# Optimization experiments

Hardware: AMD Instinct MI355X
Metric: run time of the kernel (lower is better)

Reference implementation:

```python
"""Two layers of a hybrid diffusion / flow-matching backbone over latent tokens with an un-noised context prefix.

Each layer: adaLN-modulated RMSNorm -> parallel head groups (bidirectional multi-scale retention |
bidirectional gated linear attention) that share one combined input projection and one output projection ->
gated residual; adaLN-modulated RMSNorm -> squared-ReLU MLP -> gated residual. Context tokens pass through the
same weights, are modulated by c_ctx, and read only context; each latent scan starts from the final context
state of the same direction.

Inputs:  x (BATCH, SEQ, D_MODEL), c (BATCH, D_MODEL), ctx (BATCH, CTX_LEN, D_MODEL), c_ctx (D_MODEL,),
         per-layer weights stacked on a leading DEPTH axis.
Output:  (BATCH, SEQ, D_MODEL) latent stream after the final RMSNorm.
"""
import jax
import jax.numpy as jnp
from jax import lax
import numpy as np

D_MODEL = 1024
BATCH = 8
SEQ = 4096
DEPTH = 2

GRID_W = 64
CTX_LEN = 256
N_RET_HEADS = 4
RET_HEAD_DIM = 128
N_GLA_HEADS = 4
GLA_KEY_DIM = 64
GLA_VAL_DIM = 128
GLA_GATE_RANK = 16
GLA_GATE_NORM = 16.0
D_FF = 4 * D_MODEL
CHUNK = 64
ROPE_BASE = 10000.0
LN2 = 0.6931471805599453
EPS = 1e-6

RET_W = N_RET_HEADS * RET_HEAD_DIM
GLA_K = N_GLA_HEADS * GLA_KEY_DIM
GLA_V = N_GLA_HEADS * GLA_VAL_DIM
MIX_W = RET_W + GLA_V
IN_SPLITS = (RET_W, RET_W, RET_W, RET_W, GLA_K, GLA_K, GLA_V, GLA_V, GLA_GATE_RANK, GLA_GATE_RANK)
IN_W = 4 * RET_W + 2 * GLA_K + 2 * GLA_V + 2 * GLA_GATE_RANK


def rmsnorm(x, g):
    xf = x.astype(jnp.float32)
    y = xf * lax.rsqrt(jnp.mean(xf * xf, axis=-1, keepdims=True) + EPS)
    return (y * g.astype(jnp.float32)).astype(x.dtype)


def head_layernorm(o):
    of = o.astype(jnp.float32)
    mu = jnp.mean(of, axis=-1, keepdims=True)
    var = jnp.mean(jnp.square(of - mu), axis=-1, keepdims=True)
    return ((of - mu) * lax.rsqrt(var + EPS)).astype(o.dtype)


def modulate(h, shift, scale):
    return h * (1.0 + scale) + shift


def to_heads(t, n_heads):
    b, l, _ = t.shape
    return t.reshape(b, l, n_heads, -1).transpose(0, 2, 1, 3)


def from_heads(t):
    b, h, l, d = t.shape
    return t.transpose(0, 2, 1, 3).reshape(b, l, h * d)


def grid_positions(n_rows):
    row = jnp.repeat(jnp.arange(n_rows), GRID_W).astype(jnp.float32)
    col = jnp.tile(jnp.arange(GRID_W), n_rows).astype(jnp.float32)
    return row, col


def rotary_2d(t, row_pos, col_pos):
    d = t.shape[-1]
    half = d // 2
    nf = half // 2
    inv = ROPE_BASE ** (-jnp.arange(nf, dtype=jnp.float32) / nf)

    def rot(u, p):
        ang = p[:, None] * inv[None, :]
        cos, sin = jnp.cos(ang), jnp.sin(ang)
        u1, u2 = u[..., :nf], u[..., nf:]
        return jnp.concatenate([u1 * cos - u2 * sin, u1 * sin + u2 * cos], axis=-1)

    tf = t.astype(jnp.float32)
    out = jnp.concatenate([rot(tf[..., :half], row_pos), rot(tf[..., half:], col_pos)], axis=-1)
    return out.astype(t.dtype)


def chunked_gated_linear_attention(q, k, v, log_a, s0, strict):
    """Chunkwise-recurrent gated linear attention.
    State: S_t = diag(a_t) S_{t-1} + k_t^T v_t.
    inclusive: o_t = q_t S_t ; strict: o_t = (q_t * a_t) S_{t-1}.
    q, k (B,H,L,dk); v (B,H,L,dv); log_a (B,H,L,dg) with dg in {1, dk}; s0 (B,H,dk,dv).
    """
    b_, h_, l_, _ = q.shape
    dv = v.shape[-1]
    n_chunks = l_ // CHUNK
    f32 = jnp.float32

    def blocks(t):
        return t.astype(f32).reshape(b_, h_, n_chunks, CHUNK, t.shape[-1]).transpose(2, 0, 1, 3, 4)

    qs, ks, vs, gs = blocks(q), blocks(k), blocks(v), blocks(log_a)
    mask = jnp.tril(jnp.ones((CHUNK, CHUNK), dtype=bool), -1 if strict else 0)

    def step(s, blk):
        qc, kc, vc, gc = blk
        cum = jnp.cumsum(gc, axis=-2)
        cum_last = cum[..., -1:, :]
        q_dec = qc * jnp.exp(cum)
        k_inv = kc * jnp.exp(-cum)
        k_end = kc * jnp.exp(cum_last - cum)
        scores = jnp.where(mask, jnp.einsum('bhtd,bhsd->bhts', q_dec, k_inv), 0.0)
        o = jnp.einsum('bhts,bhsv->bhtv', scores, vc) + jnp.einsum('bhtd,bhdv->bhtv', q_dec, s)
        s_new = jnp.exp(cum_last[..., 0, :])[..., :, None] * s + jnp.einsum('bhsd,bhsv->bhdv', k_end, vc)
        return s_new, o

    s_fin, o = lax.scan(step, s0.astype(f32), (qs, ks, vs, gs))
    o = o.transpose(1, 2, 0, 3, 4).reshape(b_, h_, l_, dv)
    return o.astype(v.dtype), s_fin


def bidirectional_scan(lat_in, ctx_in):
    """Forward (inclusive) + backward (strict) scans; context scans start from zero state and read only
    context; each latent scan starts from the final context state of its own direction."""
    q, k, v, a_f, a_b = lat_in
    cq, ck, cv, ca_f, ca_b = ctx_in
    b_, h_, _, dk = q.shape
    dv = v.shape[-1]
    zero = jnp.zeros((b_, h_, dk, dv), jnp.float32)

    def flip(t):
        return jnp.flip(t, axis=2)

    c_f, s_f = chunked_gated_linear_attention(cq, ck, cv, ca_f, zero, False)
    x_f, _ = chunked_gated_linear_attention(q, k, v, a_f, s_f, False)
    c_b, s_b = chunked_gated_linear_attention(flip(cq), flip(ck), flip(cv), flip(ca_b), zero, True)
    x_b, _ = chunked_gated_linear_attention(flip(q), flip(k), flip(v), flip(a_b), s_b, True)
    return x_f + flip(x_b), c_f + flip(c_b)


def project_in(h, w_in):
    offsets = np.cumsum(np.array(IN_SPLITS))[:-1].tolist()
    return jnp.split(h @ w_in, offsets, axis=-1)


def gla_log_gate(d, up, ub):
    return jax.nn.log_sigmoid((d @ up + ub).astype(jnp.float32)) / GLA_GATE_NORM


def hybrid_mixer(h, hc, w_in, ret_decay, gate_up, gate_b, gla_norm_g, row_pos, col_pos, need_ctx):
    lat = project_in(h, w_in)
    cx = project_in(hc, w_in)
    log_gamma = jnp.log1p(-jnp.exp(ret_decay.astype(jnp.float32)))

    def retention_inputs(parts, rotate):
        q = to_heads(parts[0], N_RET_HEADS) * (RET_HEAD_DIM ** -0.5)
        k = to_heads(parts[1], N_RET_HEADS)
        if rotate:
            q = rotary_2d(q, row_pos, col_pos)
            k = rotary_2d(k, row_pos, col_pos)
        v = to_heads(parts[2], N_RET_HEADS)
        shape = q.shape[:3] + (1,)
        a_f = jnp.broadcast_to(log_gamma[0][None, :, None, None], shape)
        a_b = jnp.broadcast_to(log_gamma[1][None, :, None, None], shape)
        return q, k, v, a_f, a_b

    def gla_inputs(parts):
        q = to_heads(parts[4], N_GLA_HEADS) * (GLA_KEY_DIM ** -0.5)
        k = to_heads(parts[5], N_GLA_HEADS)
        v = to_heads(parts[6], N_GLA_HEADS)
        a_f = to_heads(gla_log_gate(parts[8], gate_up[0], gate_b[0]), N_GLA_HEADS)
        a_b = to_heads(gla_log_gate(parts[9], gate_up[1], gate_b[1]), N_GLA_HEADS)
        return q, k, v, a_f, a_b

    r_lat, r_ctx = bidirectional_scan(retention_inputs(lat, True), retention_inputs(cx, False))
    g_lat, g_ctx = bidirectional_scan(gla_inputs(lat), gla_inputs(cx))

    def merge(r, g, parts):
        ret = from_heads(head_layernorm(r)) * jax.nn.silu(parts[3])
        gla = from_heads(rmsnorm(g, gla_norm_g)) * jax.nn.silu(parts[7])
        return jnp.concatenate([ret, gla], axis=-1)

    y_lat = merge(r_lat, g_lat, lat)
    y_ctx = merge(r_ctx, g_ctx, cx) if need_ctx else None
    return y_lat, y_ctx


def squared_relu_mlp(h, w1, w2):
    return jnp.square(jax.nn.relu(h @ w1)) @ w2


def setup_inputs(seed: int = 0) -> dict:
    key = jax.random.key(seed)
    ks = jax.random.split(key, 17)
    f32 = jnp.float32

    def nrm(k, shape, s):
        return jax.random.normal(k, shape, f32) * s

    heads = jnp.arange(N_RET_HEADS, dtype=f32)
    base = jnp.stack([-(5.0 + heads) * LN2, -(5.5 + heads) * LN2], axis=0)
    ret_decay = base[None] + nrm(ks[8], (DEPTH, 2, N_RET_HEADS), 0.01)
    return {
        'x': nrm(ks[0], (BATCH, SEQ, D_MODEL), 1.0),
        'c': nrm(ks[1], (BATCH, D_MODEL), 1.0),
        'ctx': nrm(ks[2], (BATCH, CTX_LEN, D_MODEL), 1.0),
        'c_ctx': nrm(ks[3], (D_MODEL,), 1.0),
        'ada_w': nrm(ks[4], (DEPTH, D_MODEL, 6 * D_MODEL), 0.5 * D_MODEL ** -0.5),
        'ada_b': nrm(ks[5], (DEPTH, 6 * D_MODEL), 0.02),
        'norm1_g': 1.0 + nrm(ks[6], (DEPTH, D_MODEL), 0.02),
        'w_in': nrm(ks[7], (DEPTH, D_MODEL, IN_W), D_MODEL ** -0.5),
        'ret_decay': ret_decay,
        'gla_gate_up': nrm(ks[9], (DEPTH, 2, GLA_GATE_RANK, GLA_K), GLA_GATE_RANK ** -0.5),
        'gla_gate_b': nrm(ks[10], (DEPTH, 2, GLA_K), 0.1),
        'gla_norm_g': 1.0 + nrm(ks[11], (DEPTH, GLA_VAL_DIM), 0.02),
        'w_out': nrm(ks[12], (DEPTH, MIX_W, D_MODEL), MIX_W ** -0.5),
        'norm2_g': 1.0 + nrm(ks[13], (DEPTH, D_MODEL), 0.02),
        'w_mlp1': nrm(ks[14], (DEPTH, D_MODEL, D_FF), D_MODEL ** -0.5),
        'w_mlp2': nrm(ks[15], (DEPTH, D_FF, D_MODEL), D_FF ** -0.5),
        'final_g': 1.0 + nrm(ks[16], (D_MODEL,), 0.02),
    }


def reference(x, c, ctx, c_ctx, ada_w, ada_b, norm1_g, w_in, ret_decay, gla_gate_up, gla_gate_b,
              gla_norm_g, w_out, norm2_g, w_mlp1, w_mlp2, final_g):
    n_rows = x.shape[1] // GRID_W
    row_pos, col_pos = grid_positions(n_rows)
    silu_c = jax.nn.silu(c)
    silu_cc = jax.nn.silu(c_ctx)
    for layer in range(DEPTH):
        need_ctx = layer < DEPTH - 1
        mod_x = silu_c @ ada_w[layer] + ada_b[layer]
        mod_c = silu_cc @ ada_w[layer] + ada_b[layer]
        sh1, sc1, g1, sh2, sc2, g2 = [m[:, None, :] for m in jnp.split(mod_x, 6, axis=-1)]
        csh1, csc1, cg1, csh2, csc2, cg2 = jnp.split(mod_c, 6, axis=-1)

        hx = modulate(rmsnorm(x, norm1_g[layer]), sh1, sc1)
        hc = modulate(rmsnorm(ctx, norm1_g[layer]), csh1, csc1)
        mx, mc = hybrid_mixer(hx, hc, w_in[layer], ret_decay[layer], gla_gate_up[layer], gla_gate_b[layer],
                              gla_norm_g[layer], row_pos, col_pos, need_ctx)
        x = x + g1 * (mx @ w_out[layer])
        hx = modulate(rmsnorm(x, norm2_g[layer]), sh2, sc2)
        x = x + g2 * squared_relu_mlp(hx, w_mlp1[layer], w_mlp2[layer])

        if need_ctx:
            ctx = ctx + cg1 * (mc @ w_out[layer])
            hc = modulate(rmsnorm(ctx, norm2_g[layer]), csh2, csc2)
            ctx = ctx + cg2 * squared_relu_mlp(hc, w_mlp1[layer], w_mlp2[layer])
    return rmsnorm(x, final_g)
```

## Files before the change

kernel.hip:

```cpp
#include <hip/hip_runtime.h>
#include <hip/hip_cooperative_groups.h>
#include <cstdio>
namespace cg = cooperative_groups;

#ifndef MULTI
#define MULTI 0
#endif

#define LAS __attribute__((address_space(3)))
typedef unsigned short bf16_t;
typedef short bf16x8 __attribute__((ext_vector_type(8)));
typedef float f32x4 __attribute__((ext_vector_type(4)));
typedef unsigned u32x2 __attribute__((ext_vector_type(2)));
typedef unsigned u32x4 __attribute__((ext_vector_type(4)));

constexpr int DM = 1024, NB = 8, SEQ = 4096, CTXL = 256, NLAT = NB * SEQ, NCTX = NB * CTXL, MTOT = NLAT + NCTX;
constexpr int INW = 3616, INWP = 3840, DFF = 4096;
constexpr int NPHASE = 18;
constexpr int LDS_BYTES = 131072;

constexpr size_t WS_WIN = 0;
constexpr size_t WS_WOUT = WS_WIN + (size_t)2 * INWP * DM * 2;
constexpr size_t WS_W1 = WS_WOUT + (size_t)2 * DM * DM * 2;
constexpr size_t WS_W2 = WS_W1 + (size_t)2 * DFF * DM * 2;
constexpr size_t WS_MOD = WS_W2 + (size_t)2 * DM * DFF * 2;
constexpr size_t WS_TAB = WS_MOD + (size_t)2 * 9 * 6 * DM * 4;
constexpr size_t WS_XCTX = WS_TAB + (size_t)2 * 2048 * 4;
constexpr size_t WS_H = WS_XCTX + (size_t)NCTX * DM * 4;
constexpr size_t WS_P = WS_H + (size_t)MTOT * DM * 2;
constexpr size_t WS_OB = WS_P + (size_t)MTOT * INW * 2;
constexpr size_t WS_END = WS_OB + (size_t)MTOT * DM * 2;
static_assert((size_t)MTOT * DFF * 2 <= WS_END - WS_P, "hmlp alias");
static_assert(WS_END <= (size_t)536870912, "ws");

struct Params {
    const float* x; const float* c; const float* ctx; const float* c_ctx; const float* ada_w; const float* ada_b; const float* norm1_g;
    const float* w_in; const float* ret_decay; const float* gate_up; const float* gate_b; const float* gla_norm_g; const float* w_out;
    const float* norm2_g; const float* w_mlp1; const float* w_mlp2; const float* final_g;
    float* out; unsigned char* ws; int ph_lo, ph_hi;
};

typedef float f32x2_t __attribute__((ext_vector_type(2)));
typedef __bf16 bf16x2_t __attribute__((ext_vector_type(2)));
__device__ __forceinline__ unsigned cvt_pk_bf16(float lo, float hi) { f32x2_t v = {lo, hi}; bf16x2_t b = __builtin_convertvector(v, bf16x2_t); return __builtin_bit_cast(unsigned, b); }
__device__ __forceinline__ bf16_t f2bf(float f) { return (bf16_t)(cvt_pk_bf16(f, 0.f) & 0xffffu); }
__device__ __forceinline__ float bf2f(short b) { return __uint_as_float(((unsigned)(unsigned short)b) << 16); }
__device__ __forceinline__ int otid() { int t = threadIdx.x; asm volatile("" : "+v"(t)); return t; }
__device__ __forceinline__ float silu_f(float v) { return v / (1.f + __expf(-v)); }

namespace pg8 {
constexpr int BM = 256, BK = 64, HALF = 128, HTB = HALF * BK * 2, STAGE_BYTES = 8 * HTB, NXCD = 8, WGM = 8;
__host__ __device__ __forceinline__ int lds_byte(int r, int c) { const int st = (r >> 4) * 2 + (c >> 5), rr = r & 15, cc = c & 31, ob = rr * 64 + cc * 2; return st * 1024 + (ob ^ (((ob >> 9) & 1) << 5)); }
__host__ __device__ __forceinline__ void stage_rc(int b, int& R, int& C) { const int st = b / 1024, sb = b % 1024, swz = sb ^ (((sb >> 9) & 1) << 5); R = (st >> 1) * 16 + swz / 64; C = (st & 1) * 32 + (swz % 64) / 2; }
__host__ __device__ __forceinline__ int perm32(int rho) { const int n = rho >> 4, i = rho & 15; return 8 * (i >> 2) + 4 * n + (i & 3); }
struct Unit { int pm, pn; };
struct Gemm { const bf16_t* A; const bf16_t* Bt; int M, N, K; };
struct StaticOrder {
    int nM, nN, nwg, G, c;
    __host__ __device__ void init(int M, int N, int G_, int c_) { nM = M / BM; nN = N / BM; nwg = nM * nN; G = G_; c = c_; }
    __host__ __device__ bool next(int i, Unit& u) const {
        const long L = (long)i * G + c; if (L >= nwg) return false;
        int wgid = (int)L; { const int q = nwg / NXCD, r = nwg % NXCD, xcd = wgid % NXCD, off = wgid / NXCD; wgid = (xcd < r ? xcd * (q + 1) : r * (q + 1) + (xcd - r) * q) + off; }
        const int nig = WGM * nN, gid = wgid / nig, fm = gid * WGM, gsz = (nM - fm) < WGM ? (nM - fm) : WGM;
        u.pm = fm + ((wgid % nig) % gsz); u.pn = (wgid % nig) / gsz; return true;
    }
    __device__ __forceinline__ void a_ready(const Unit&) const {}
    __device__ __forceinline__ void done(const Unit&) const {}
};

template <class Epi, class Sched>
__device__ __forceinline__ void gemm_phase(LAS unsigned char* lds, const Gemm g, const Sched& S, const Epi& E) {
    const int tid = otid(), wid = __builtin_amdgcn_readfirstlane(tid >> 6), lane = tid & 63, wr = wid >> 2, wc = wid & 3, fr = lane & 15, fq = lane >> 4;
    const int K = g.K, nt = K / BK;
    unsigned voffA[2], voffB[2];
#pragma unroll
    for (int i = 0; i < 2; ++i) { int R, C; stage_rc(tid * 16 + i * 8192, R, C); const int Rb = Epi::PERM ? ((R & ~31) + perm32(R & 31)) : R;
        voffA[i] = (unsigned)(R * K + C) * 2u; voffB[i] = (unsigned)(Rb * K + C) * 2u; }
    const size_t kstep = (size_t)(BK * 2);
    const size_t hstep = (size_t)HALF * K * 2;
    const size_t tstep = 2 * hstep;
    const unsigned ldsw = (unsigned)wid * 1024u;
    const int aoff = lds_byte(wr * 64 + fr, fq * 8), boff = lds_byte(wc * 32 + fr, fq * 8);
#define PG8_SA(b, h) (((b) * 2 + (h)) * HTB)
#define PG8_SB(b, h) ((4 + (b) * 2 + (h)) * HTB)
#define PG8_STAGE(bufoff, gbase, voff) do { _Pragma("unroll") for (int _i = 0; _i < 2; ++_i) \
        __builtin_amdgcn_global_load_lds((const unsigned*)((const char*)(gbase) + (voff)[_i]), (LAS unsigned*)(lds + (bufoff) + ldsw + _i * 8192), 16, 0, 0); } while (0)
#define PG8_LDA(dst, b, h) do { _Pragma("unroll") for (int m = 0; m < 4; ++m) _Pragma("unroll") for (int k = 0; k < 2; ++k) dst[m][k] = *(const LAS bf16x8*)(lds + PG8_SA(b, h) + aoff + m * 2048 + k * 1024); } while (0)
#define PG8_LDB(dst, b, h) do { _Pragma("unroll") for (int n = 0; n < 2; ++n) _Pragma("unroll") for (int k = 0; k < 2; ++k) dst[n][k] = *(const LAS bf16x8*)(lds + PG8_SB(b, h) + boff + n * 2048 + k * 1024); } while (0)
#define PG8_MMA(ai, bj, At, Bt) do { __builtin_amdgcn_s_setprio(1); _Pragma("unroll") for (int m = 0; m < 4; ++m) _Pragma("unroll") for (int n = 0; n < 2; ++n) _Pragma("unroll") for (int k = 0; k < 2; ++k) \
        acc[ai][bj][m][n] = __builtin_amdgcn_mfma_f32_16x16x32_bf16(Bt[n][k], At[m][k], acc[ai][bj][m][n], 0, 0, 0); __builtin_amdgcn_s_setprio(0); } while (0)
#define PG8_WAIT_V(n) asm volatile("s_waitcnt vmcnt(" #n ")" ::: "memory")
#define PG8_WAIT_L(n) asm volatile("s_waitcnt lgkmcnt(" #n ")" ::: "memory")
#define PG8_BAR __builtin_amdgcn_s_barrier()
#define PG8_SCHED __builtin_amdgcn_sched_barrier(0)
    Unit cur, nxt; int ui = 0;
    if (!S.next(0, cur)) return;
    f32x4 acc[2][2][4][2];
#pragma unroll
    for (int a = 0; a < 2; ++a)
#pragma unroll
        for (int b = 0; b < 2; ++b)
#pragma unroll
            for (int m = 0; m < 4; ++m)
#pragma unroll
                for (int n = 0; n < 2; ++n) acc[a][b][m][n] = (f32x4){0.f, 0.f, 0.f, 0.f};
    bf16x8 At[4][2], B0[2][2], B1[2][2];
    const char* cA = (const char*)g.A + (size_t)cur.pm * tstep; const char* cB = (const char*)g.Bt + (size_t)cur.pn * tstep;
    S.a_ready(cur);
    PG8_STAGE(PG8_SB(0, 0), cB, voffB); PG8_STAGE(PG8_SA(0, 0), cA, voffA); PG8_STAGE(PG8_SB(0, 1), cB + hstep, voffB); PG8_STAGE(PG8_SA(0, 1), cA + hstep, voffA);
    if (wr == 1) PG8_BAR;
    PG8_WAIT_V(4); PG8_BAR;
    PG8_STAGE(PG8_SB(1, 0), cB + kstep, voffB); PG8_STAGE(PG8_SA(1, 0), cA + kstep, voffA); PG8_STAGE(PG8_SB(1, 1), cB + hstep + kstep, voffB);
    PG8_WAIT_V(6); PG8_BAR;
    for (;;) {
        const bool has_next = S.next(ui + 1, nxt);
        const char* nA = has_next ? (const char*)g.A + (size_t)nxt.pm * tstep : cA; const char* nB = has_next ? (const char*)g.Bt + (size_t)nxt.pn * tstep : cB;
        for (int t = 0; t < nt; t += 2) {
            const bool last = (t == nt - 2);
            const char* a1 = cA + (size_t)(t + 1) * kstep;
            const char* a2 = last ? nA : cA + (size_t)(t + 2) * kstep; const char* b2 = last ? nB : cB + (size_t)(t + 2) * kstep;
            const char* a3 = a2 + kstep; const char* b3 = b2 + kstep;
            if (last && has_next) S.a_ready(nxt);
            PG8_LDB(B0, 0, 0); PG8_SCHED; PG8_LDA(At, 0, 0); PG8_STAGE(PG8_SA(1, 1), a1 + hstep, voffA);
            PG8_WAIT_L(8); PG8_BAR; PG8_WAIT_L(0); PG8_MMA(0, 0, At, B0); PG8_BAR; PG8_SCHED;
            PG8_LDB(B1, 0, 1); PG8_STAGE(PG8_SB(0, 0), b2, voffB);
            PG8_BAR; PG8_WAIT_L(0); PG8_MMA(0, 1, At, B1); PG8_BAR;
            PG8_LDA(At, 0, 1); PG8_STAGE(PG8_SA(0, 0), a2, voffA);
            PG8_BAR; PG8_WAIT_L(0); PG8_MMA(1, 0, At, B0); PG8_BAR; PG8_SCHED;
            PG8_STAGE(PG8_SB(0, 1), b2 + hstep, voffB);
            PG8_WAIT_V(6); PG8_BAR; PG8_MMA(1, 1, At, B1); PG8_BAR;
            PG8_LDB(B0, 1, 0); PG8_SCHED; PG8_LDA(At, 1, 0); PG8_STAGE(PG8_SA(0, 1), a2 + hstep, voffA);
            PG8_WAIT_L(8); PG8_BAR; PG8_WAIT_L(0); PG8_MMA(0, 0, At, B0); PG8_BAR; PG8_SCHED;
            PG8_LDB(B1, 1, 1); PG8_STAGE(PG8_SB(1, 0), b3, voffB);
            PG8_BAR; PG8_WAIT_L(0); PG8_MMA(0, 1, At, B1); PG8_BAR;
            PG8_LDA(At, 1, 1); PG8_STAGE(PG8_SA(1, 0), a3, voffA);
            PG8_BAR; PG8_WAIT_L(0); PG8_MMA(1, 0, At, B0); PG8_BAR; PG8_SCHED;
            PG8_STAGE(PG8_SB(1, 1), b3 + hstep, voffB);
            PG8_WAIT_V(6); PG8_BAR; PG8_MMA(1, 1, At, B1); PG8_BAR;
        }
        E(acc, cur, wr, wc, fr, fq);
        if (!has_next) break;
#pragma unroll
        for (int a = 0; a < 2; ++a)
#pragma unroll
            for (int b = 0; b < 2; ++b)
#pragma unroll
                for (int m = 0; m < 4; ++m)
#pragma unroll
                    for (int n = 0; n < 2; ++n) acc[a][b][m][n] = (f32x4){0.f, 0.f, 0.f, 0.f};
        cur = nxt; cA = nA; cB = nB; ++ui;
    }
    PG8_WAIT_V(0);
    if (wr == 0) PG8_BAR;
    PG8_BAR;
#undef PG8_SA
#undef PG8_SB
#undef PG8_STAGE
#undef PG8_LDA
#undef PG8_LDB
#undef PG8_MMA
#undef PG8_WAIT_V
#undef PG8_WAIT_L
#undef PG8_BAR
#undef PG8_SCHED
}
}

struct EpiP {
    static constexpr bool PERM = false;
    bf16_t* P;
    __device__ __forceinline__ void operator()(const f32x4 (&acc)[2][2][4][2], const pg8::Unit& u, int wr, int wc, int fr, int fq) const {
        const int row0 = u.pm * 256 + wr * 64 + fr, col0 = u.pn * 256 + wc * 32 + 4 * fq;
#pragma unroll
        for (int ai = 0; ai < 2; ++ai)
#pragma unroll
            for (int m = 0; m < 4; ++m) { bf16_t* rowp = P + (size_t)(row0 + ai * 128 + m * 16) * INW;
#pragma unroll
                for (int bj = 0; bj < 2; ++bj)
#pragma unroll
                    for (int n = 0; n < 2; ++n) { const int c = col0 + bj * 128 + n * 16; const f32x4 v = acc[ai][bj][m][n];
                        if (c < INW) { u32x2 w2; w2.x = cvt_pk_bf16(v[0], v[1]); w2.y = cvt_pk_bf16(v[2], v[3]); *(u32x2*)(rowp + c) = w2; } } }
    }
};
struct EpiRelu2 {
    static constexpr bool PERM = false;
    bf16_t* O;
    __device__ __forceinline__ void operator()(const f32x4 (&acc)[2][2][4][2], const pg8::Unit& u, int wr, int wc, int fr, int fq) const {
        const int row0 = u.pm * 256 + wr * 64 + fr, col0 = u.pn * 256 + wc * 32 + 4 * fq;
#pragma unroll
        for (int ai = 0; ai < 2; ++ai)
#pragma unroll
            for (int m = 0; m < 4; ++m) { bf16_t* rowp = O + (size_t)(row0 + ai * 128 + m * 16) * DFF;
#pragma unroll
                for (int bj = 0; bj < 2; ++bj)
#pragma unroll
                    for (int n = 0; n < 2; ++n) { const int c = col0 + bj * 128 + n * 16; f32x4 v = acc[ai][bj][m][n];
#pragma unroll
                        for (int j = 0; j < 4; ++j) { const float r = fmaxf(v[j], 0.f); v[j] = r * r; }
                        u32x2 w2; w2.x = cvt_pk_bf16(v[0], v[1]); w2.y = cvt_pk_bf16(v[2], v[3]); *(u32x2*)(rowp + c) = w2; } }
    }
};
struct EpiRes {
    static constexpr bool PERM = false;
    const float* xin_lat; const float* xin_ctx; float* xout_lat; float* xout_ctx; const float* gate;
    __device__ __forceinline__ void operator()(const f32x4 (&acc)[2][2][4][2], const pg8::Unit& u, int wr, int wc, int fr, int fq) const {
        const int row0 = u.pm * 256 + wr * 64 + fr, col0 = u.pn * 256 + wc * 32 + 4 * fq;
        const int rb = u.pm * 256;
        const bool isctx = rb >= NLAT;
        const int bidx = isctx ? 8 : (rb >> 12);
        const float* xi = isctx ? xin_ctx - (size_t)NLAT * DM : xin_lat;
        float* xo = isctx ? xout_ctx - (size_t)NLAT * DM : xout_lat;
        const float* gp = gate + (size_t)bidx * 6 * DM;
        f32x4 gv[2][2];
#pragma unroll
        for (int bj = 0; bj < 2; ++bj)
#pragma unroll
            for (int n = 0; n < 2; ++n) gv[bj][n] = *(const f32x4*)(gp + col0 + bj * 128 + n * 16);
#pragma unroll
        for (int ai = 0; ai < 2; ++ai)
#pragma unroll
            for (int m = 0; m < 4; ++m) { const size_t ro = (size_t)(row0 + ai * 128 + m * 16) * DM;
#pragma unroll
                for (int bj = 0; bj < 2; ++bj)
#pragma unroll
                    for (int n = 0; n < 2; ++n) { const int c = col0 + bj * 128 + n * 16; const f32x4 xv = *(const f32x4*)(xi + ro + c);
                        *(f32x4*)(xo + ro + c) = xv + gv[bj][n] * acc[ai][bj][m][n]; } }
    }
};

__device__ void transpose_tile(const float* __restrict__ src, int K, int N, bf16_t* __restrict__ dst, int tk, int tn, float* tile) {
    const int tid = otid(), k0 = tk * 64, n0 = tn * 64, cl = tid & 63, r0 = tid >> 6;
#pragma unroll
    for (int i = 0; i < 8; ++i) { const int r = r0 + 8 * i, n = n0 + cl; tile[r * 65 + cl] = (n < N) ? src[(size_t)(k0 + r) * N + n] : 0.f; }
    __syncthreads();
#pragma unroll
    for (int i = 0; i < 8; ++i) { const int rn = r0 + 8 * i; dst[(size_t)(n0 + rn) * K + k0 + cl] = f2bf(tile[cl * 65 + rn]); }
    __syncthreads();
}
__device__ void phase_prep(const Params& p, unsigned char* lds) {
    float* tile = (float*)lds;
    const int tid = otid();
    constexpr int T_IN = 16 * 60, T_OUT = 16 * 16, T_1 = 16 * 64, T_2 = 64 * 16, T_L = T_IN + T_OUT + T_1 + T_2;
    for (int t = blockIdx.x; t < 2 * T_L; t += gridDim.x) {
        const int l = t / T_L; int r = t % T_L;
        if (r < T_IN) transpose_tile(p.w_in + (size_t)l * DM * INW, DM, INW, (bf16_t*)(p.ws + WS_WIN) + (size_t)l * INWP * DM, r / 60, r % 60, tile);
        else if ((r -= T_IN) < T_OUT) transpose_tile(p.w_out + (size_t)l * DM * DM, DM, DM, (bf16_t*)(p.ws + WS_WOUT) + (size_t)l * DM * DM, r / 16, r % 16, tile);
        else if ((r -= T_OUT) < T_1) transpose_tile(p.w_mlp1 + (size_t)l * DM * DFF, DM, DFF, (bf16_t*)(p.ws + WS_W1) + (size_t)l * DFF * DM, r / 64, r % 64, tile);
        else { r -= T_1; transpose_tile(p.w_mlp2 + (size_t)l * DFF * DM, DFF, DM, (bf16_t*)(p.ws + WS_W2) + (size_t)l * DM * DFF, r / 16, r % 16, tile); }
    }
    float* red = (float*)lds;
    const int w = tid >> 6, lane = tid & 63;
    for (int it = blockIdx.x; it < 2 * 96; it += gridDim.x) {
        const int l = it / 96, j0 = (it % 96) * 64;
        float a[9];
#pragma unroll
        for (int r = 0; r < 9; ++r) a[r] = 0.f;
        const float* wp = p.ada_w + (size_t)l * DM * 6 * DM + j0 + lane;
        for (int k = w * 128; k < w * 128 + 128; ++k) {
            const float wv = wp[(size_t)k * 6 * DM];
#pragma unroll
            for (int r = 0; r < 9; ++r) { const float cv = (r < 8) ? p.c[r * DM + k] : p.c_ctx[k]; a[r] += silu_f(cv) * wv; }
        }
        __syncthreads();
#pragma unroll
        for (int r = 0; r < 9; ++r) red[(w * 9 + r) * 64 + lane] = a[r];
        __syncthreads();
        for (int idx = tid; idx < 9 * 64; idx += 512) { const int r = idx >> 6, ln = idx & 63; float s = 0.f;
#pragma unroll
            for (int ww = 0; ww < 8; ++ww) s += red[(ww * 9 + r) * 64 + ln];
            ((float*)(p.ws + WS_MOD))[((size_t)l * 9 + r) * 6 * DM + j0 + ln] = s + p.ada_b[(size_t)l * 6 * DM + j0 + ln]; }
    }
    if (blockIdx.x == gridDim.x - 1) {
        float* tab = (float*)(p.ws + WS_TAB);
        for (int idx = tid; idx < 2048; idx += 512) { const int pos = idx >> 5, i = idx & 31; const float inv = powf(10000.0f, -(float)i / 32.0f); const float ang = (float)pos * inv;
            tab[idx] = cosf(ang); tab[2048 + idx] = sinf(ang); }
    }
    __syncthreads();
}

__device__ __forceinline__ const float* xrow(const float* lat, const float* ctx, int m) { return m < NLAT ? lat + (size_t)m * DM : ctx + (size_t)(m - NLAT) * DM; }
__device__ void phase_norm(const Params& p, const float* xl, const float* xc, const float* g, const float* mod_l, int sh_off, int nrows) {
    const int tid_ = otid(); const int lane = tid_ & 63, gw = blockIdx.x * 8 + (tid_ >> 6), nw = gridDim.x * 8;
    bf16_t* H = (bf16_t*)(p.ws + WS_H);
    for (int m = gw; m < nrows; m += nw) {
        const float* xr = xrow(xl, xc, m);
        const int b = m < NLAT ? (m >> 12) : 8;
        const float* sh = mod_l + (size_t)b * 6 * DM + sh_off; const float* sc = sh + DM;
        f32x4 v[4]; float ss = 0.f;
#pragma unroll
        for (int i = 0; i < 4; ++i) { v[i] = *(const f32x4*)(xr + 4 * lane + 256 * i); ss += v[i][0] * v[i][0] + v[i][1] * v[i][1] + v[i][2] * v[i][2] + v[i][3] * v[i][3]; }
#pragma unroll
        for (int o = 32; o >= 1; o >>= 1) ss += __shfl_xor(ss, o);
        const float rinv = rsqrtf(ss * (1.0f / DM) + 1e-6f);
#pragma unroll
        for (int i = 0; i < 4; ++i) { const int c = 4 * lane + 256 * i; const f32x4 gg = *(const f32x4*)(g + c), s1 = *(const f32x4*)(sc + c), s0 = *(const f32x4*)(sh + c);
            f32x4 y;
#pragma unroll
            for (int j = 0; j < 4; ++j) y[j] = (v[i][j] * rinv * gg[j]) * (1.f + s1[j]) + s0[j];
            u32x2 w2; w2.x = cvt_pk_bf16(y[0], y[1]); w2.y = cvt_pk_bf16(y[2], y[3]); *(u32x2*)(H + (size_t)m * DM + c) = w2; }
    }
}
__device__ void phase_final(const Params& p) {
    const int tid_ = otid(); const int lane = tid_ & 63, gw = blockIdx.x * 8 + (tid_ >> 6), nw = gridDim.x * 8;
    for (int m = gw; m < NLAT; m += nw) {
        float* xr = p.out + (size_t)m * DM;
        f32x4 v[4]; float ss = 0.f;
#pragma unroll
        for (int i = 0; i < 4; ++i) { v[i] = *(const f32x4*)(xr + 4 * lane + 256 * i); ss += v[i][0] * v[i][0] + v[i][1] * v[i][1] + v[i][2] * v[i][2] + v[i][3] * v[i][3]; }
#pragma unroll
        for (int o = 32; o >= 1; o >>= 1) ss += __shfl_xor(ss, o);
        const float rinv = rsqrtf(ss * (1.0f / DM) + 1e-6f);
#pragma unroll
        for (int i = 0; i < 4; ++i) { const int c = 4 * lane + 256 * i; const f32x4 gg = *(const f32x4*)(p.final_g + c);
            f32x4 y;
#pragma unroll
            for (int j = 0; j < 4; ++j) y[j] = v[i][j] * rinv * gg[j];
            *(f32x4*)(xr + c) = y; }
    }
}

__device__ void phase_merge(const Params& p, int l, int nrows) {
    const int tid_ = otid(); const int lane = tid_ & 63, gw = blockIdx.x * 8 + (tid_ >> 6), nw = gridDim.x * 8;
    bf16_t* H = (bf16_t*)(p.ws + WS_H); const bf16_t* OB = (const bf16_t*)(p.ws + WS_OB); const bf16_t* P = (const bf16_t*)(p.ws + WS_P);
    const bool isgla = lane >= 32;
    const int gcol = isgla ? (2560 + 16 * lane) : (1536 + 16 * lane);
    const float* gn = p.gla_norm_g + l * 128 + ((16 * lane) & 127);
    for (int m = gw; m < nrows; m += nw) {
        const bf16x8 f0 = *(const bf16x8*)(H + (size_t)m * DM + 16 * lane), f1 = *(const bf16x8*)(H + (size_t)m * DM + 16 * lane + 8);
#ifdef NO_SCAN
        const bf16x8 b0 = (bf16x8){0,0,0,0,0,0,0,0}, b1 = b0; (void)OB;
#else
        const bf16x8 b0 = *(const bf16x8*)(OB + (size_t)m * DM + 16 * lane), b1 = *(const bf16x8*)(OB + (size_t)m * DM + 16 * lane + 8);
#endif
        const bf16x8 g0 = *(const bf16x8*)(P + (size_t)m * INW + gcol), g1 = *(const bf16x8*)(P + (size_t)m * INW + gcol + 8);
        float r[16]; float s1 = 0.f, s2 = 0.f;
#pragma unroll
        for (int j = 0; j < 8; ++j) { r[j] = bf2f(f0[j]) + bf2f(b0[j]); r[8 + j] = bf2f(f1[j]) + bf2f(b1[j]); }
#ifdef SANITIZE
#pragma unroll
        for (int j = 0; j < 16; ++j) { if (!(fabsf(r[j]) < 1e30f)) r[j] = 0.f; }
#endif
#ifdef SKIP_GLA
        if (isgla) {
#pragma unroll
            for (int j = 0; j < 16; ++j) r[j] = 0.f; }
#endif
#ifdef SKIP_RET
        if (!isgla) {
#pragma unroll
            for (int j = 0; j < 16; ++j) r[j] = 0.f; }
#endif
#pragma unroll
        for (int j = 0; j < 16; ++j) { s1 += r[j]; s2 += r[j] * r[j]; }
#pragma unroll
        for (int o = 1; o <= 4; o <<= 1) { s1 += __shfl_xor(s1, o); s2 += __shfl_xor(s2, o); }
        float y[16];
        if (!isgla) {
            const float mu = s1 * (1.f / 128.f); float sv = 0.f;
#pragma unroll
            for (int j = 0; j < 16; ++j) { const float d = r[j] - mu; sv += d * d; }
#pragma unroll
            for (int o = 1; o <= 4; o <<= 1) sv += __shfl_xor(sv, o);
            const float rs = rsqrtf(sv * (1.f / 128.f) + 1e-6f);
#pragma unroll
            for (int j = 0; j < 16; ++j) y[j] = (r[j] - mu) * rs;
        } else {
            float sv = 0.f;
#pragma unroll
            for (int o = 1; o <= 4; o <<= 1) sv += __shfl_xor(sv, o);
            const float rs = rsqrtf(s2 * (1.f / 128.f) + 1e-6f);
#pragma unroll
            for (int j = 0; j < 16; ++j) y[j] = r[j] * rs * gn[j] + 0.f * sv;
        }
        u32x4 o0, o1;
#pragma unroll
        for (int j = 0; j < 8; ++j) { y[j] *= silu_f(bf2f(g0[j])); y[8 + j] *= silu_f(bf2f(g1[j])); }
        o0.x = cvt_pk_bf16(y[0], y[1]); o0.y = cvt_pk_bf16(y[2], y[3]); o0.z = cvt_pk_bf16(y[4], y[5]); o0.w = cvt_pk_bf16(y[6], y[7]);
        o1.x = cvt_pk_bf16(y[8], y[9]); o1.y = cvt_pk_bf16(y[10], y[11]); o1.z = cvt_pk_bf16(y[12], y[13]); o1.w = cvt_pk_bf16(y[14], y[15]);
        *(u32x4*)(H + (size_t)m * DM + 16 * lane) = o0; *(u32x4*)(H + (size_t)m * DM + 16 * lane + 8) = o1;
    }
}

template <int DK, bool GLA>
__device__ __forceinline__ void scan_item(const Params& p, int l, unsigned char* lds, int b, int h, int dir, int dvs) {
    constexpr int QS = DK + 8, TS = 72, NT = DK / 32, NKS = DK / 32;
    bf16_t* QD = (bf16_t*)lds;
    bf16_t* KI = QD + 64 * QS;
    bf16_t* ST = KI + 64 * QS;
    bf16_t* KET = ST + 64 * QS;
    bf16_t* VT = KET + DK * TS;
    bf16_t* SC = VT + 64 * TS;
    float* DVEC = (float*)(SC + 64 * TS);
    float* CL = DVEC + DK;
    float* CUM = CL + DK;
    float* UP = CUM + 64 * 68;
    const int tid = otid(), lane = tid & 63, w = tid >> 6, fr = lane & 15, fq = lane >> 4;
    const bf16_t* P = (const bf16_t*)(p.ws + WS_P);
    bf16_t* O = (bf16_t*)(p.ws + (dir ? WS_OB : WS_H));
    const float* TABC = (const float*)(p.ws + WS_TAB); const float* TABS = TABC + 2048;
    const int ocol = (GLA ? 512 : 0) + 128 * h + 64 * dvs;
    const int qcol = GLA ? 2048 + 64 * h : 128 * h, kcol = GLA ? 2304 + 64 * h : 512 + 128 * h, vcol = (GLA ? 2560 : 1024) + 128 * h + 64 * dvs;
    float g = 0.f;
    if (!GLA) g = log1pf(-__expf(p.ret_decay[l * 8 + dir * 4 + h]));
    const int dkt = (DK == 128) ? w : (w >> 1);
    const int dvt0 = (DK == 128) ? 0 : 2 * (w & 1);
    f32x4 S[NT];
#pragma unroll
    for (int i = 0; i < NT; ++i) S[i] = (f32x4){0.f, 0.f, 0.f, 0.f};
    __syncthreads();
    for (int i = tid; i < 64 * QS / 2; i += 512) ((unsigned*)ST)[i] = 0u;
    if (GLA) {
        for (int i = tid; i < 16 * 64; i += 512) UP[i] = p.gate_up[((size_t)(l * 2 + dir) * 16 + (i >> 6)) * 256 + 64 * h + (i & 63)];
        if (tid < 64) UP[1024 + tid] = p.gate_b[(l * 2 + dir) * 256 + 64 * h + tid];
    } else {
        if (tid < DK) DVEC[tid] = __expf(64.f * g);
    }
    __syncthreads();
    for (int step = 0; step < 68; ++step) {
        const bool isctx = step < 4;
        const int chunk = dir == 0 ? (isctx ? step : step - 4) : (isctx ? 3 - step : 67 - step);
        const int m0 = isctx ? (NLAT + b * CTXL + chunk * 64) : (b * SEQ + chunk * 64);
        if (GLA) {
            const bf16_t* dp = P + (size_t)(m0 + lane) * INW + 3584 + 16 * dir;
            const bf16x8 d0 = *(const bf16x8*)dp, d1 = *(const bf16x8*)(dp + 8);
            float df[16];
#pragma unroll
            for (int r = 0; r < 8; ++r) { df[r] = bf2f(d0[r]); df[8 + r] = bf2f(d1[r]); }
#pragma unroll
            for (int c = 0; c < 8; ++c) {
                const int ch = 8 * w + c;
                float z = UP[1024 + ch];
#pragma unroll
                for (int r = 0; r < 16; ++r) z += df[r] * UP[r * 64 + ch];
                float v = (fminf(z, 0.f) - log1pf(__expf(-fabsf(z)))) * (1.0f / 16.0f);
                if (dir == 0) {
#pragma unroll
                    for (int o = 1; o < 64; o <<= 1) { const float t = __shfl_up(v, o); if (lane >= o) v += t; }
                } else {
#pragma unroll
                    for (int o = 1; o < 64; o <<= 1) { const float t = __shfl_down(v, o); if (lane + o < 64) v += t; }
                }
                CUM[lane * 68 + ch] = v;
                const float tot = __shfl(v, dir == 0 ? 63 : 0);
                if (lane == 0) { CL[ch] = tot; DVEC[ch] = __expf(tot); }
            }
            __syncthreads();
        }
        {
            const int s = tid >> 3;
            const bf16_t* rowp = P + (size_t)(m0 + s) * INW;
            if (!GLA) {
                const int pr = tid & 7, c8a = (pr & 3) + 8 * (pr >> 2);
                const bf16x8 q1 = *(const bf16x8*)(rowp + qcol + 8 * c8a), q2 = *(const bf16x8*)(rowp + qcol + 8 * (c8a + 4));
                const bf16x8 k1 = *(const bf16x8*)(rowp + kcol + 8 * c8a), k2 = *(const bf16x8*)(rowp + kcol + 8 * (c8a + 4));
                const float cum = dir == 0 ? g * (float)(s + 1) : g * (float)(64 - s), cl = 64.f * g;
                const float eq = __expf(cum) * 0.08838834764831845f, eki = __expf(-cum), eke = __expf(cl - cum);
                float cs[8], sn[8];
                if (!isctx) {
                    const int pos = (pr >> 2) ? s : chunk;
                    const f32x4 c0 = *(const f32x4*)(TABC + pos * 32 + 8 * (pr & 3)), c1 = *(const f32x4*)(TABC + pos * 32 + 8 * (pr & 3) + 4);
                    const f32x4 s0 = *(const f32x4*)(TABS + pos * 32 + 8 * (pr & 3)), s1 = *(const f32x4*)(TABS + pos * 32 + 8 * (pr & 3) + 4);
#pragma unroll
                    for (int j = 0; j < 4; ++j) { cs[j] = c0[j]; cs[4 + j] = c1[j]; sn[j] = s0[j]; sn[4 + j] = s1[j]; }
                } else {
#pragma unroll
                    for (int j = 0; j < 8; ++j) { cs[j] = 1.f; sn[j] = 0.f; }
                }
                float qa[8], qb[8], ka[8], kb[8];
#pragma unroll
                for (int j = 0; j < 8; ++j) {
                    const float a1 = bf2f(q1[j]), a2 = bf2f(q2[j]), b1 = bf2f(k1[j]), b2 = bf2f(k2[j]);
                    qa[j] = a1 * cs[j] - a2 * sn[j]; qb[j] = a1 * sn[j] + a2 * cs[j];
                    ka[j] = b1 * cs[j] - b2 * sn[j]; kb[j] = b1 * sn[j] + b2 * cs[j];
                }
                u32x4 o;
                o.x = cvt_pk_bf16(qa[0] * eq, qa[1] * eq); o.y = cvt_pk_bf16(qa[2] * eq, qa[3] * eq); o.z = cvt_pk_bf16(qa[4] * eq, qa[5] * eq); o.w = cvt_pk_bf16(qa[6] * eq, qa[7] * eq);
                *(u32x4*)(QD + s * QS + 8 * c8a) = o;
                o.x = cvt_pk_bf16(qb[0] * eq, qb[1] * eq); o.y = cvt_pk_bf16(qb[2] * eq, qb[3] * eq); o.z = cvt_pk_bf16(qb[4] * eq, qb[5] * eq); o.w = cvt_pk_bf16(qb[6] * eq, qb[7] * eq);
                *(u32x4*)(QD + s * QS + 8 * (c8a + 4)) = o;
                o.x = cvt_pk_bf16(ka[0] * eki, ka[1] * eki); o.y = cvt_pk_bf16(ka[2] * eki, ka[3] * eki); o.z = cvt_pk_bf16(ka[4] * eki, ka[5] * eki); o.w = cvt_pk_bf16(ka[6] * eki, ka[7] * eki);
                *(u32x4*)(KI + s * QS + 8 * c8a) = o;
                o.x = cvt_pk_bf16(kb[0] * eki, kb[1] * eki); o.y = cvt_pk_bf16(kb[2] * eki, kb[3] * eki); o.z = cvt_pk_bf16(kb[4] * eki, kb[5] * eki); o.w = cvt_pk_bf16(kb[6] * eki, kb[7] * eki);
                *(u32x4*)(KI + s * QS + 8 * (c8a + 4)) = o;
#pragma unroll
                for (int j = 0; j < 8; ++j) { KET[(8 * c8a + j) * TS + s] = f2bf(ka[j] * eke); KET[(8 * (c8a + 4) + j) * TS + s] = f2bf(kb[j] * eke); }
            } else {
                const int c8 = tid & 7;
                const bf16x8 q1 = *(const bf16x8*)(rowp + qcol + 8 * c8), k1 = *(const bf16x8*)(rowp + kcol + 8 * c8);
                const f32x4 cu0 = *(const f32x4*)(CUM + s * 68 + 8 * c8), cu1 = *(const f32x4*)(CUM + s * 68 + 8 * c8 + 4);
                const f32x4 cl0 = *(const f32x4*)(CL + 8 * c8), cl1 = *(const f32x4*)(CL + 8 * c8 + 4);
                float qd[8], ki[8];
#pragma unroll
                for (int j = 0; j < 8; ++j) {
                    const float cu = j < 4 ? cu0[j & 3] : cu1[j & 3], cl = j < 4 ? cl0[j & 3] : cl1[j & 3];
                    const float qv = bf2f(q1[j]), kv = bf2f(k1[j]);
                    qd[j] = qv * 0.125f * __expf(cu); ki[j] = kv * __expf(-cu);
                    KET[(8 * c8 + j) * TS + s] = f2bf(kv * __expf(cl - cu));
                }
                u32x4 o;
                o.x = cvt_pk_bf16(qd[0], qd[1]); o.y = cvt_pk_bf16(qd[2], qd[3]); o.z = cvt_pk_bf16(qd[4], qd[5]); o.w = cvt_pk_bf16(qd[6], qd[7]);
                *(u32x4*)(QD + s * QS + 8 * c8) = o;
                o.x = cvt_pk_bf16(ki[0], ki[1]); o.y = cvt_pk_bf16(ki[2], ki[3]); o.z = cvt_pk_bf16(ki[4], ki[5]); o.w = cvt_pk_bf16(ki[6], ki[7]);
                *(u32x4*)(KI + s * QS + 8 * c8) = o;
            }
            {
                const int c8 = tid & 7;
                const bf16x8 v1 = *(const bf16x8*)(rowp + vcol + 8 * c8);
#pragma unroll
                for (int j = 0; j < 8; ++j) VT[(8 * c8 + j) * TS + s] = (bf16_t)v1[j];
            }
        }
        __syncthreads();
        {
            const int tt = w >> 1;
#pragma unroll
            for (int si = 0; si < 2; ++si) {
                const int st = 2 * (w & 1) + si;
                f32x4 acc = (f32x4){0.f, 0.f, 0.f, 0.f};
#pragma unroll
                for (int ks = 0; ks < NKS; ++ks) {
                    const bf16x8 a = *(const bf16x8*)(KI + (16 * st + fr) * QS + 32 * ks + 8 * fq);
                    const bf16x8 bb = *(const bf16x8*)(QD + (16 * tt + fr) * QS + 32 * ks + 8 * fq);
                    acc = __builtin_amdgcn_mfma_f32_16x16x32_bf16(a, bb, acc, 0, 0, 0);
                }
                const int t = 16 * tt + fr, s0 = 16 * st + 4 * fq;
                float v[4];
#pragma unroll
                for (int r = 0; r < 4; ++r) { const int s = s0 + r; const bool keep = dir == 0 ? (s <= t) : (s > t); v[r] = keep ? acc[r] : 0.f; }
                u32x2 w2; w2.x = cvt_pk_bf16(v[0], v[1]); w2.y = cvt_pk_bf16(v[2], v[3]);
                *(u32x2*)(SC + t * TS + s0) = w2;
            }
        }
        __syncthreads();
        {
            const int tt = w >> 1;
#pragma unroll
            for (int di = 0; di < 2; ++di) {
                const int dvt = 2 * (w & 1) + di;
                f32x4 acc = (f32x4){0.f, 0.f, 0.f, 0.f};
#pragma unroll
                for (int ks = 0; ks < 2; ++ks) {
                    const bf16x8 a = *(const bf16x8*)(VT + (16 * dvt + fr) * TS + 32 * ks + 8 * fq);
                    const bf16x8 bb = *(const bf16x8*)(SC + (16 * tt + fr) * TS + 32 * ks + 8 * fq);
                    acc = __builtin_amdgcn_mfma_f32_16x16x32_bf16(a, bb, acc, 0, 0, 0);
                }
#pragma unroll
                for (int ks = 0; ks < NKS; ++ks) {
                    const bf16x8 a = *(const bf16x8*)(ST + (16 * dvt + fr) * QS + 32 * ks + 8 * fq);
                    const bf16x8 bb = *(const bf16x8*)(QD + (16 * tt + fr) * QS + 32 * ks + 8 * fq);
                    acc = __builtin_amdgcn_mfma_f32_16x16x32_bf16(a, bb, acc, 0, 0, 0);
                }
                u32x2 w2; w2.x = cvt_pk_bf16(acc[0], acc[1]); w2.y = cvt_pk_bf16(acc[2], acc[3]);
                *(u32x2*)(O + (size_t)(m0 + 16 * tt + fr) * DM + ocol + 16 * dvt + 4 * fq) = w2;
            }
            const f32x4 dv4 = *(const f32x4*)(DVEC + 16 * dkt + 4 * fq);
#pragma unroll
            for (int i = 0; i < NT; ++i) {
                const int dvt = dvt0 + i;
                S[i] = S[i] * dv4;
#pragma unroll
                for (int ks = 0; ks < 2; ++ks) {
                    const bf16x8 a = *(const bf16x8*)(KET + (16 * dkt + fr) * TS + 32 * ks + 8 * fq);
                    const bf16x8 bb = *(const bf16x8*)(VT + (16 * dvt + fr) * TS + 32 * ks + 8 * fq);
                    S[i] = __builtin_amdgcn_mfma_f32_16x16x32_bf16(a, bb, S[i], 0, 0, 0);
                }
            }
        }
        __syncthreads();
#pragma unroll
        for (int i = 0; i < NT; ++i) {
            const int dvt = dvt0 + i;
            u32x2 w2; w2.x = cvt_pk_bf16(S[i][0], S[i][1]); w2.y = cvt_pk_bf16(S[i][2], S[i][3]);
            *(u32x2*)(ST + (16 * dvt + fr) * QS + 16 * dkt + 4 * fq) = w2;
        }
    }
    __syncthreads();
}
__device__ void phase_scan(const Params& p, int l, unsigned char* lds) {
    for (int it = blockIdx.x; it < 256; it += gridDim.x) {
        const int isgla = it & 1, r = it >> 1;
        const int dvs = r & 1, dir = (r >> 1) & 1, h = (r >> 2) & 3, b = r >> 4;
#ifdef SKIP_GLA
        if (isgla) continue;
#endif
#ifdef SKIP_RET
        if (!isgla) continue;
#endif
        if (isgla) scan_item<64, true>(p, l, lds, b, h, dir, dvs);
        else scan_item<128, false>(p, l, lds, b, h, dir, dvs);
    }
}

__global__ void __launch_bounds__(512, 2) fwd_megakernel(Params p) {
    extern __shared__ __attribute__((aligned(16))) unsigned char shm[];
    cg::grid_group grid = cg::this_grid();
    const float* MOD = (const float*)(p.ws + WS_MOD);
    for (int ph = p.ph_lo; ph < p.ph_hi; ++ph) {
        if (ph == 0) phase_prep(p, shm);
        else if (ph == NPHASE - 1) phase_final(p);
        else {
            const int l = (ph - 1) >> 3, sub = (ph - 1) & 7;
            const float* mod_l = MOD + (size_t)l * 9 * 6 * DM;
            const float* xin_lat = l == 0 ? p.x : p.out; const float* xin_ctx = l == 0 ? p.ctx : (const float*)(p.ws + WS_XCTX);
            float* xo_lat = p.out; float* xo_ctx = (float*)(p.ws + WS_XCTX);
            const int mrows = l == 0 ? MTOT : NLAT;
            bf16_t* H = (bf16_t*)(p.ws + WS_H); bf16_t* Pm = (bf16_t*)(p.ws + WS_P);
            pg8::StaticOrder S;
            if (sub == 0) phase_norm(p, xin_lat, xin_ctx, p.norm1_g + l * DM, mod_l, 0, MTOT);
#ifndef NO_G1
            else if (sub == 1) { pg8::Gemm g{H, (const bf16_t*)(p.ws + WS_WIN) + (size_t)l * INWP * DM, MTOT, INWP, DM}; S.init(g.M, g.N, gridDim.x, blockIdx.x);
                EpiP E{Pm}; pg8::gemm_phase(( LAS unsigned char*)shm, g, S, E); }
#endif
#ifndef NO_SCAN
            else if (sub == 2) phase_scan(p, l, shm);
#endif
            else if (sub == 3) phase_merge(p, l, mrows);
#ifndef NO_G2
            else if (sub == 4) { pg8::Gemm g{H, (const bf16_t*)(p.ws + WS_WOUT) + (size_t)l * DM * DM, mrows, DM, DM}; S.init(g.M, g.N, gridDim.x, blockIdx.x);
                EpiRes E{xin_lat, xin_ctx, xo_lat, xo_ctx, mod_l + 2 * DM}; pg8::gemm_phase((LAS unsigned char*)shm, g, S, E); }
#endif
            else if (sub == 5) phase_norm(p, xo_lat, xo_ctx, p.norm2_g + l * DM, mod_l, 3 * DM, mrows);
#ifndef NO_G3
            else if (sub == 6) { pg8::Gemm g{H, (const bf16_t*)(p.ws + WS_W1) + (size_t)l * DFF * DM, mrows, DFF, DM}; S.init(g.M, g.N, gridDim.x, blockIdx.x);
                EpiRelu2 E{Pm}; pg8::gemm_phase((LAS unsigned char*)shm, g, S, E); }
#endif
#ifndef NO_G4
            else if (sub == 7) { pg8::Gemm g{Pm, (const bf16_t*)(p.ws + WS_W2) + (size_t)l * DM * DFF, mrows, DM, DFF}; S.init(g.M, g.N, gridDim.x, blockIdx.x);
                EpiRes E{xo_lat, xo_ctx, xo_lat, xo_ctx, mod_l + 5 * DM}; pg8::gemm_phase((LAS unsigned char*)shm, g, S, E); }
#endif
        }
        if (ph + 1 < p.ph_hi) grid.sync();
    }
}

extern "C" void kernel_launch(void* const* d_in, const int* in_sizes, int n_in, void* d_out, int out_size, void* d_ws, size_t ws_size, hipStream_t stream) {
    static int grid_blocks = 0;
    if (!grid_blocks) {
        int dev = 0, cus = 0, per_cu = 0;
        hipGetDevice(&dev);
        hipDeviceGetAttribute(&cus, hipDeviceAttributeMultiprocessorCount, dev);
        if (hipFuncSetAttribute((const void*)fwd_megakernel, hipFuncAttributeMaxDynamicSharedMemorySize, LDS_BYTES) != hipSuccess) fprintf(stderr, "hipFuncSetAttribute failed\n");
        if (hipOccupancyMaxActiveBlocksPerMultiprocessor(&per_cu, (const void*)fwd_megakernel, 512, LDS_BYTES) != hipSuccess || per_cu < 1) { fprintf(stderr, "occupancy query: %d\n", per_cu); per_cu = 1; }
        (void)hipGetLastError();
        grid_blocks = cus * per_cu;
        if (ws_size < WS_END) fprintf(stderr, "workspace too small: %zu < %zu\n", ws_size, (size_t)WS_END);
    }
    Params p{};
    p.x = (const float*)d_in[0]; p.c = (const float*)d_in[1]; p.ctx = (const float*)d_in[2]; p.c_ctx = (const float*)d_in[3]; p.ada_w = (const float*)d_in[4];
    p.ada_b = (const float*)d_in[5]; p.norm1_g = (const float*)d_in[6]; p.w_in = (const float*)d_in[7]; p.ret_decay = (const float*)d_in[8];
    p.gate_up = (const float*)d_in[9]; p.gate_b = (const float*)d_in[10]; p.gla_norm_g = (const float*)d_in[11]; p.w_out = (const float*)d_in[12];
    p.norm2_g = (const float*)d_in[13]; p.w_mlp1 = (const float*)d_in[14]; p.w_mlp2 = (const float*)d_in[15]; p.final_g = (const float*)d_in[16];
    p.out = (float*)d_out; p.ws = (unsigned char*)d_ws;
#if MULTI
    for (int ph = 0; ph < NPHASE; ++ph) {
        p.ph_lo = ph; p.ph_hi = ph + 1;
        hipLaunchKernelGGL(fwd_megakernel, dim3(grid_blocks), dim3(512), LDS_BYTES, stream, p);
    }
#else
    p.ph_lo = 0; p.ph_hi = NPHASE;
    void* args[] = {&p};
    hipError_t e = hipLaunchCooperativeKernel((const void*)fwd_megakernel, dim3(grid_blocks), dim3(512), args, LDS_BYTES, stream);
    if (e != hipSuccess) fprintf(stderr, "cooperative launch failed: %s (grid %d)\n", hipGetErrorString(e), grid_blocks);
#endif
}
```

Baseline: 4.308 ms.

## Prefetch next scan chunk into registers and XOR-swizzle transposed LDS tiles

In the chunked retention/GLA scan, the global loads of q, k, v, gate inputs and rotary tables for the next chunk are now issued one step ahead into registers. This hides global memory latency behind the current chunk's MFMA work. The transposed K and V tiles in LDS are written and read through an XOR swizzle of the 8-element column group, to cut bank conflicts on the strided transpose stores. log1pf is also replaced by a fast __logf(1+x). The costs are higher register pressure under launch bounds of 512 threads with 2 blocks per CU, and slightly lower precision in the gate computation.

```diff
diff --git a/kernel.hip b/kernel.hip
--- a/kernel.hip
+++ b/kernel.hip
@@ -416,13 +416,31 @@
         if (tid < DK) DVEC[tid] = __expf(64.f * g);
     }
     __syncthreads();
+    const int s_a = tid >> 3, pr = tid & 7, c8a = (pr & 3) + 8 * (pr >> 2), c8g = tid & 7;
+    bf16x8 nq1, nq2, nk1, nk2, nv1, nd0, nd1; f32x4 nc0, nc1, ns0, ns1;
+    nq2 = nq1 = nk1 = nk2 = nv1 = nd0 = nd1 = (bf16x8){0, 0, 0, 0, 0, 0, 0, 0}; nc0 = nc1 = ns0 = ns1 = (f32x4){0.f, 0.f, 0.f, 0.f};
+#define SCAN_STEP_GEOM(stp, isctx_, chunk_, m0_) \
+    const bool isctx_ = (stp) < 4; \
+    const int chunk_ = dir == 0 ? (isctx_ ? (stp) : (stp) - 4) : (isctx_ ? 3 - (stp) : 67 - (stp)); \
+    const int m0_ = isctx_ ? (NLAT + b * CTXL + chunk_ * 64) : (b * SEQ + chunk_ * 64);
+#define SCAN_ISSUE(stp) do { SCAN_STEP_GEOM(stp, ic_, ch_, mm_) \
+        const bf16_t* rp_ = P + (size_t)(mm_ + s_a) * INW; \
+        if (GLA) { const bf16_t* dp_ = P + (size_t)(mm_ + lane) * INW + 3584 + 16 * dir; nd0 = *(const bf16x8*)dp_; nd1 = *(const bf16x8*)(dp_ + 8); \
+            nq1 = *(const bf16x8*)(rp_ + qcol + 8 * c8g); nk1 = *(const bf16x8*)(rp_ + kcol + 8 * c8g); } \
+        else { nq1 = *(const bf16x8*)(rp_ + qcol + 8 * c8a); nq2 = *(const bf16x8*)(rp_ + qcol + 8 * (c8a + 4)); \
+            nk1 = *(const bf16x8*)(rp_ + kcol + 8 * c8a); nk2 = *(const bf16x8*)(rp_ + kcol + 8 * (c8a + 4)); \
+            const int pos_ = ic_ ? 0 : ((pr >> 2) ? s_a : ch_); \
+            nc0 = *(const f32x4*)(TABC + pos_ * 32 + 8 * (pr & 3)); nc1 = *(const f32x4*)(TABC + pos_ * 32 + 8 * (pr & 3) + 4); \
+            ns0 = *(const f32x4*)(TABS + pos_ * 32 + 8 * (pr & 3)); ns1 = *(const f32x4*)(TABS + pos_ * 32 + 8 * (pr & 3) + 4); } \
+        nv1 = *(const bf16x8*)(rp_ + vcol + 8 * c8g); } while (0)
+#define TSW(row, sgrp) ((row) * TS + (((((sgrp)) ^ ((row) >> 4)) & 7) << 3))
+    SCAN_ISSUE(0);
     for (int step = 0; step < 68; ++step) {
-        const bool isctx = step < 4;
-        const int chunk = dir == 0 ? (isctx ? step : step - 4) : (isctx ? 3 - step : 67 - step);
-        const int m0 = isctx ? (NLAT + b * CTXL + chunk * 64) : (b * SEQ + chunk * 64);
+        SCAN_STEP_GEOM(step, isctx, chunk, m0)
+        const bf16x8 q1 = nq1, q2 = nq2, k1 = nk1, k2 = nk2, v1 = nv1, d0 = nd0, d1 = nd1; const f32x4 tc0 = nc0, tc1 = nc1, ts0 = ns0, ts1 = ns1;
+        { const int nstep = step + 1 < 68 ? step + 1 : 67; SCAN_ISSUE(nstep); }
+        (void)chunk;
         if (GLA) {
-            const bf16_t* dp = P + (size_t)(m0 + lane) * INW + 3584 + 16 * dir;
-            const bf16x8 d0 = *(const bf16x8*)dp, d1 = *(const bf16x8*)(dp + 8);
             float df[16];
 #pragma unroll
             for (int r = 0; r < 8; ++r) { df[r] = bf2f(d0[r]); df[8 + r] = bf2f(d1[r]); }
@@ -432,7 +450,7 @@
                 float z = UP[1024 + ch];
 #pragma unroll
                 for (int r = 0; r < 16; ++r) z += df[r] * UP[r * 64 + ch];
-                float v = (fminf(z, 0.f) - log1pf(__expf(-fabsf(z)))) * (1.0f / 16.0f);
+                float v = (fminf(z, 0.f) - __logf(1.f + __expf(-fabsf(z)))) * (1.0f / 16.0f);
                 if (dir == 0) {
 #pragma unroll
                     for (int o = 1; o < 64; o <<= 1) { const float t = __shfl_up(v, o); if (lane >= o) v += t; }
@@ -447,25 +465,13 @@
             __syncthreads();
         }
         {
-            const int s = tid >> 3;
-            const bf16_t* rowp = P + (size_t)(m0 + s) * INW;
+            const int s = s_a;
             if (!GLA) {
-                const int pr = tid & 7, c8a = (pr & 3) + 8 * (pr >> 2);
-                const bf16x8 q1 = *(const bf16x8*)(rowp + qcol + 8 * c8a), q2 = *(const bf16x8*)(rowp + qcol + 8 * (c8a + 4));
-                const bf16x8 k1 = *(const bf16x8*)(rowp + kcol + 8 * c8a), k2 = *(const bf16x8*)(rowp + kcol + 8 * (c8a + 4));
                 const float cum = dir == 0 ? g * (float)(s + 1) : g * (float)(64 - s), cl = 64.f * g;
                 const float eq = __expf(cum) * 0.08838834764831845f, eki = __expf(-cum), eke = __expf(cl - cum);
                 float cs[8], sn[8];
-                if (!isctx) {
-                    const int pos = (pr >> 2) ? s : chunk;
-                    const f32x4 c0 = *(const f32x4*)(TABC + pos * 32 + 8 * (pr & 3)), c1 = *(const f32x4*)(TABC + pos * 32 + 8 * (pr & 3) + 4);
-                    const f32x4 s0 = *(const f32x4*)(TABS + pos * 32 + 8 * (pr & 3)), s1 = *(const f32x4*)(TABS + pos * 32 + 8 * (pr & 3) + 4);
-#pragma unroll
-                    for (int j = 0; j < 4; ++j) { cs[j] = c0[j]; cs[4 + j] = c1[j]; sn[j] = s0[j]; sn[4 + j] = s1[j]; }
-                } else {
-#pragma unroll
-                    for (int j = 0; j < 8; ++j) { cs[j] = 1.f; sn[j] = 0.f; }
-                }
+#pragma unroll
+                for (int j = 0; j < 4; ++j) { cs[j] = isctx ? 1.f : tc0[j]; cs[4 + j] = isctx ? 1.f : tc1[j]; sn[j] = isctx ? 0.f : ts0[j]; sn[4 + j] = isctx ? 0.f : ts1[j]; }
                 float qa[8], qb[8], ka[8], kb[8];
 #pragma unroll
                 for (int j = 0; j < 8; ++j) {
@@ -483,10 +489,9 @@
                 o.x = cvt_pk_bf16(kb[0] * eki, kb[1] * eki); o.y = cvt_pk_bf16(kb[2] * eki, kb[3] * eki); o.z = cvt_pk_bf16(kb[4] * eki, kb[5] * eki); o.w = cvt_pk_bf16(kb[6] * eki, kb[7] * eki);
                 *(u32x4*)(KI + s * QS + 8 * (c8a + 4)) = o;
 #pragma unroll
-                for (int j = 0; j < 8; ++j) { KET[(8 * c8a + j) * TS + s] = f2bf(ka[j] * eke); KET[(8 * (c8a + 4) + j) * TS + s] = f2bf(kb[j] * eke); }
+                for (int j = 0; j < 8; ++j) { KET[TSW(8 * c8a + j, s >> 3) + (s & 7)] = f2bf(ka[j] * eke); KET[TSW(8 * (c8a + 4) + j, s >> 3) + (s & 7)] = f2bf(kb[j] * eke); }
             } else {
-                const int c8 = tid & 7;
-                const bf16x8 q1 = *(const bf16x8*)(rowp + qcol + 8 * c8), k1 = *(const bf16x8*)(rowp + kcol + 8 * c8);
+                const int c8 = c8g;
                 const f32x4 cu0 = *(const f32x4*)(CUM + s * 68 + 8 * c8), cu1 = *(const f32x4*)(CUM + s * 68 + 8 * c8 + 4);
                 const f32x4 cl0 = *(const f32x4*)(CL + 8 * c8), cl1 = *(const f32x4*)(CL + 8 * c8 + 4);
                 float qd[8], ki[8];
@@ -495,7 +500,7 @@
                     const float cu = j < 4 ? cu0[j & 3] : cu1[j & 3], cl = j < 4 ? cl0[j & 3] : cl1[j & 3];
                     const float qv = bf2f(q1[j]), kv = bf2f(k1[j]);
                     qd[j] = qv * 0.125f * __expf(cu); ki[j] = kv * __expf(-cu);
-                    KET[(8 * c8 + j) * TS + s] = f2bf(kv * __expf(cl - cu));
+                    KET[TSW(8 * c8 + j, s >> 3) + (s & 7)] = f2bf(kv * __expf(cl - cu));
                 }
                 u32x4 o;
                 o.x = cvt_pk_bf16(qd[0], qd[1]); o.y = cvt_pk_bf16(qd[2], qd[3]); o.z = cvt_pk_bf16(qd[4], qd[5]); o.w = cvt_pk_bf16(qd[6], qd[7]);
@@ -504,10 +509,9 @@
                 *(u32x4*)(KI + s * QS + 8 * c8) = o;
             }
             {
-                const int c8 = tid & 7;
-                const bf16x8 v1 = *(const bf16x8*)(rowp + vcol + 8 * c8);
-#pragma unroll
-                for (int j = 0; j < 8; ++j) VT[(8 * c8 + j) * TS + s] = (bf16_t)v1[j];
+                const int c8 = c8g;
+#pragma unroll
+                for (int j = 0; j < 8; ++j) VT[TSW(8 * c8 + j, s >> 3) + (s & 7)] = (bf16_t)v1[j];
             }
         }
         __syncthreads();
@@ -540,7 +544,7 @@
                 f32x4 acc = (f32x4){0.f, 0.f, 0.f, 0.f};
 #pragma unroll
                 for (int ks = 0; ks < 2; ++ks) {
-                    const bf16x8 a = *(const bf16x8*)(VT + (16 * dvt + fr) * TS + 32 * ks + 8 * fq);
+                    const bf16x8 a = *(const bf16x8*)(VT + TSW(16 * dvt + fr, 4 * ks + fq));
                     const bf16x8 bb = *(const bf16x8*)(SC + (16 * tt + fr) * TS + 32 * ks + 8 * fq);
                     acc = __builtin_amdgcn_mfma_f32_16x16x32_bf16(a, bb, acc, 0, 0, 0);
                 }
@@ -560,8 +564,8 @@
                 S[i] = S[i] * dv4;
 #pragma unroll
                 for (int ks = 0; ks < 2; ++ks) {
-                    const bf16x8 a = *(const bf16x8*)(KET + (16 * dkt + fr) * TS + 32 * ks + 8 * fq);
-                    const bf16x8 bb = *(const bf16x8*)(VT + (16 * dvt + fr) * TS + 32 * ks + 8 * fq);
+                    const bf16x8 a = *(const bf16x8*)(KET + TSW(16 * dkt + fr, 4 * ks + fq));
+                    const bf16x8 bb = *(const bf16x8*)(VT + TSW(16 * dvt + fr, 4 * ks + fq));
                     S[i] = __builtin_amdgcn_mfma_f32_16x16x32_bf16(a, bb, S[i], 0, 0, 0);
                 }
             }
@@ -575,6 +579,9 @@
         }
     }
     __syncthreads();
+#undef SCAN_STEP_GEOM
+#undef SCAN_ISSUE
+#undef TSW
 }
 __device__ void phase_scan(const Params& p, int l, unsigned char* lds) {
     for (int it = blockIdx.x; it < 256; it += gridDim.x) {
```

Result: faster. 3.954 ms (-8.2%).
